# Optimization experiments

Hardware: AMD Instinct MI355X
Metric: run time of the kernel (lower is better)

Reference implementation:

```python
"""Hybrid streaming-encoder trunk: DEPTH sandwich-normed residual layers.

Even layers: one combined input projection whose columns are split between
  (A) a short gated convolution mixer  y_A = B * dwconv3(C * h_A)  (causal, width 3)
  (B) gated linear attention (GLA) with a low-rank data-dependent forget gate,
      computed chunkwise (CHUNK frames) with a forward recurrence over chunks.
  Outputs of A and B are concatenated and sent through one output projection.
Odd layers: (C) Conformer convolution module (pointwise+GLU -> causal depthwise
  conv width 31 -> LayerNorm -> swish -> pointwise).
Every layer: dense squared-ReLU MLP (hidden 4*D_MODEL).
Every sub-layer: x <- x + RMSNorm_post(f(RMSNorm_pre(x))).

Input  x: (BATCH, SEQ, D_MODEL) float32
Output   : (BATCH, SEQ, D_MODEL)
"""
import jax, jax.numpy as jnp
from jax import lax

D_MODEL = 1024
BATCH = 1
SEQ = 16384
DEPTH = 4

CHUNK = 64
SC_WIDTH = D_MODEL // 2
SC_KERNEL = 3
GLA_HEADS = 4
GLA_DK = D_MODEL // 2 // GLA_HEADS
GLA_DV = D_MODEL // GLA_HEADS
GLA_RANK = 16
GLA_GATE_NORM = 16.0
CF_KERNEL = 31
MLP_HIDDEN = 4 * D_MODEL
EPS = 1e-6

GLA_KEY = GLA_HEADS * GLA_DK
GLA_VAL = GLA_HEADS * GLA_DV
AB_SPLIT = (SC_WIDTH, SC_WIDTH, SC_WIDTH, GLA_KEY, GLA_KEY, GLA_VAL, GLA_VAL, GLA_RANK)
AB_IN = sum(AB_SPLIT)
AB_MIX = SC_WIDTH + GLA_VAL


def rms_norm(x, g):
    xf = x.astype(jnp.float32)
    y = xf * lax.rsqrt(jnp.mean(jnp.square(xf), axis=-1, keepdims=True) + EPS)
    return (y * g.astype(jnp.float32)).astype(x.dtype)


def layer_norm(x, g, b):
    xf = x.astype(jnp.float32)
    mu = jnp.mean(xf, axis=-1, keepdims=True)
    xc = xf - mu
    y = xc * lax.rsqrt(jnp.mean(jnp.square(xc), axis=-1, keepdims=True) + EPS)
    return (y * g.astype(jnp.float32) + b.astype(jnp.float32)).astype(x.dtype)


def causal_depthwise_conv(x, w):
    K, C = w.shape
    return lax.conv_general_dilated(
        x, w[:, None, :].astype(x.dtype), window_strides=(1,), padding=[(K - 1, 0)],
        dimension_numbers=('NWC', 'WIO', 'NWC'), feature_group_count=C)


def split_cols(z, sizes):
    idx, acc = [], 0
    for s in sizes[:-1]:
        acc += s
        idx.append(acc)
    return jnp.split(z, idx, axis=-1)


def gla_chunked(q, k, v, gk, g_out, norm_g):
    """Gated linear attention. q,k,gk: (B,T,GLA_KEY); v,g_out: (B,T,GLA_VAL).
    S_t = diag(alpha_t) S_{t-1} + k_t^T v_t ; o_t = q_t S_t, computed per chunk."""
    B, T, _ = q.shape
    N = T // CHUNK
    out_dtype = v.dtype

    def heads(t, d):
        return t.reshape(B, N, CHUNK, GLA_HEADS, d).transpose(1, 0, 3, 2, 4).astype(jnp.float32)

    qh = heads(q, GLA_DK) * (GLA_DK ** -0.5)
    kh = heads(k, GLA_DK)
    vh = heads(v, GLA_DV)
    gh = heads(jax.nn.log_sigmoid(gk.astype(jnp.float32)) / GLA_GATE_NORM, GLA_DK)
    causal = jnp.tril(jnp.ones((CHUNK, CHUNK), dtype=bool))[None, None, :, :, None]

    def body(S, inp):
        qc, kc, vc, gc = inp
        b = jnp.cumsum(gc, axis=2)
        b_last = b[:, :, -1, :]
        o_inter = jnp.einsum('bhik,bhkv->bhiv', qc * jnp.exp(b), S)
        diff = b[:, :, :, None, :] - b[:, :, None, :, :]
        decay = jnp.where(causal, jnp.exp(jnp.minimum(diff, 0.0)), 0.0)
        attn = jnp.einsum('bhik,bhijk,bhjk->bhij', qc, decay, kc)
        o = o_inter + jnp.einsum('bhij,bhjv->bhiv', attn, vc)
        S_new = S * jnp.exp(b_last)[..., None] + jnp.einsum(
            'bhjk,bhjv->bhkv', kc * jnp.exp(b_last[:, :, None, :] - b), vc)
        return S_new, o

    S0 = jnp.zeros((B, GLA_HEADS, GLA_DK, GLA_DV), jnp.float32)
    _, o = lax.scan(body, S0, (qh, kh, vh, gh))
    o = o.transpose(1, 0, 3, 2, 4).reshape(B, T, GLA_HEADS, GLA_DV)
    o = rms_norm(o, norm_g) * jax.nn.silu(g_out.astype(jnp.float32).reshape(B, T, GLA_HEADS, GLA_DV))
    return o.reshape(B, T, GLA_VAL).astype(out_dtype)


def shortconv_gla_mixer(h, w_in, w_gk2, b_gk2, w_sc, gla_norm_g, w_out):
    z = h @ w_in
    sc_x, sc_b, sc_c, q, k, v, g_out, gk_lr = split_cols(z, AB_SPLIT)
    y_a = sc_b * causal_depthwise_conv(sc_c * sc_x, w_sc)
    gk = gk_lr @ w_gk2 + b_gk2
    y_b = gla_chunked(q, k, v, gk, g_out, gla_norm_g)
    return jnp.concatenate([y_a, y_b], axis=-1) @ w_out


def conformer_conv(h, w_pw1, b_pw1, w_dw, b_dw, ln_g, ln_b, w_pw2, b_pw2):
    u = h @ w_pw1 + b_pw1
    u1, u2 = jnp.split(u, 2, axis=-1)
    u = u1 * jax.nn.sigmoid(u2)
    d = causal_depthwise_conv(u, w_dw) + b_dw
    d = jax.nn.silu(layer_norm(d, ln_g, ln_b))
    return d @ w_pw2 + b_pw2


def setup_inputs(seed: int = 0) -> dict:
    key = jax.random.key(seed)
    ks = iter(jax.random.split(key, 32))
    ne = (DEPTH + 1) // 2
    no = DEPTH // 2
    D = D_MODEL

    def nrm(shape, scale):
        return jax.random.normal(next(ks), shape, jnp.float32) * scale

    def gain(shape):
        return 1.0 + nrm(shape, 0.02)

    return {
        "x": nrm((BATCH, SEQ, D), 1.0),
        "norm_mix_pre": gain((DEPTH, D)),
        "norm_mix_post": gain((DEPTH, D)),
        "norm_mlp_pre": gain((DEPTH, D)),
        "norm_mlp_post": gain((DEPTH, D)),
        "ab_w_in": nrm((ne, D, AB_IN), D ** -0.5),
        "gla_w_gk2": nrm((ne, GLA_RANK, GLA_KEY), GLA_RANK ** -0.5),
        "gla_b_gk2": nrm((ne, GLA_KEY), 0.01),
        "sc_w_conv": nrm((ne, SC_KERNEL, SC_WIDTH), SC_KERNEL ** -0.5),
        "gla_norm_g": gain((ne, GLA_DV)),
        "ab_w_out": nrm((ne, AB_MIX, D), AB_MIX ** -0.5),
        "cf_w_pw1": nrm((no, D, 2 * D), D ** -0.5),
        "cf_b_pw1": nrm((no, 2 * D), 0.01),
        "cf_w_dw": nrm((no, CF_KERNEL, D), CF_KERNEL ** -0.5),
        "cf_b_dw": nrm((no, D), 0.01),
        "cf_ln_g": gain((no, D)),
        "cf_ln_b": nrm((no, D), 0.01),
        "cf_w_pw2": nrm((no, D, D), D ** -0.5),
        "cf_b_pw2": nrm((no, D), 0.01),
        "mlp_w1": nrm((DEPTH, D, MLP_HIDDEN), D ** -0.5),
        "mlp_w2": nrm((DEPTH, MLP_HIDDEN, D), MLP_HIDDEN ** -0.5),
    }


def reference(x, norm_mix_pre, norm_mix_post, norm_mlp_pre, norm_mlp_post,
              ab_w_in, gla_w_gk2, gla_b_gk2, sc_w_conv, gla_norm_g, ab_w_out,
              cf_w_pw1, cf_b_pw1, cf_w_dw, cf_b_dw, cf_ln_g, cf_ln_b, cf_w_pw2, cf_b_pw2,
              mlp_w1, mlp_w2):
    for layer in range(DEPTH):
        i = layer // 2
        h = rms_norm(x, norm_mix_pre[layer])
        if layer % 2 == 0:
            y = shortconv_gla_mixer(h, ab_w_in[i], gla_w_gk2[i], gla_b_gk2[i],
                                    sc_w_conv[i], gla_norm_g[i], ab_w_out[i])
        else:
            y = conformer_conv(h, cf_w_pw1[i], cf_b_pw1[i], cf_w_dw[i], cf_b_dw[i],
                               cf_ln_g[i], cf_ln_b[i], cf_w_pw2[i], cf_b_pw2[i])
        x = x + rms_norm(y, norm_mix_post[layer])
        h = rms_norm(x, norm_mlp_pre[layer])
        y = jnp.square(jax.nn.relu(h @ mlp_w1[layer])) @ mlp_w2[layer]
        x = x + rms_norm(y, norm_mlp_post[layer])
    return x
```

## Files before the change

kernel.hip:

```cpp
#include <hip/hip_runtime.h>
#include <cstdio>
#include <cstdint>
namespace pg8 {
#define PG8_LAS __attribute__((address_space(3)))
typedef unsigned short bf16_t;
typedef short bf16x8 __attribute__((ext_vector_type(8)));
typedef float f32x4 __attribute__((ext_vector_type(4)));
typedef unsigned u32x4 __attribute__((ext_vector_type(4)));
constexpr int BM = 256, BK = 64, HALF = 128, HTB = HALF * BK * 2  , STAGE_BYTES = 8 * HTB, NXCD = 8, WGM = 8;

__host__ __device__ __forceinline__ int lds_byte(int r, int c) { const int st = (r >> 4) * 2 + (c >> 5), rr = r & 15, cc = c & 31, ob = rr * 64 + cc * 2; return st * 1024 + (ob ^ (((ob >> 9) & 1) << 5)); }
__host__ __device__ __forceinline__ void stage_rc(int b, int& R, int& C) { const int st = b / 1024, sb = b % 1024, swz = sb ^ (((sb >> 9) & 1) << 5); R = (st >> 1) * 16 + swz / 64; C = (st & 1) * 32 + (swz % 64) / 2; }
__host__ __device__ __forceinline__ int perm32(int rho) { const int n = rho >> 4, i = rho & 15; return 8 * (i >> 2) + 4 * n + (i & 3); }

struct Unit { int pm, pn; };
struct Gemm { const bf16_t* A; const bf16_t* Bt; int M, N, K; };

struct StaticOrder {
    int nM, nN, nwg, G, c;
    __host__ __device__ void init(int M, int N, int G_, int c_) { nM = M / BM; nN = N / BM; nwg = nM * nN; G = G_; c = c_; }
    __host__ __device__ bool next(int i, Unit& u) const {
        const long L = (long)i * G + c; if (L >= nwg) return false;
        int wgid = (int)L; { const int q = nwg / NXCD, r = nwg % NXCD, xcd = wgid % NXCD, off = wgid / NXCD; wgid = (xcd < r ? xcd * (q + 1) : r * (q + 1) + (xcd - r) * q) + off; }
        const int nig = WGM * nN, gid = wgid / nig, fm = gid * WGM, gsz = (nM - fm) < WGM ? (nM - fm) : WGM;
// ... 147 lines not shown
        const char* nA = has_next ? (const char*)g.A + (size_t)nxt.pm * tstep : cA; const char* nB = has_next ? (const char*)g.Bt + (size_t)nxt.pn * tstep : cB;
        for (int t = 0; t < nt; t += 2) {
            const bool last = (t == nt - 2);
            const char* a1 = cA + (size_t)(t + 1) * kstep;
            const char* a2 = last ? nA : cA + (size_t)(t + 2) * kstep; const char* b2 = last ? nB : cB + (size_t)(t + 2) * kstep;
            const char* a3 = a2 + kstep; const char* b3 = b2 + kstep;
            if (last && has_next) S.a_ready(nxt);
            if constexpr (SP2) {
            PG8_LDB(B0, 0, 0); PG8_LDB(B1, 0, 1); PG8_SCHED; PG8_LDA(At, 0, 0); PG8_STAGE(PG8_SA(1, 1), a1 + hstep, voffA);
            PG8_WAIT_V(8); PG8_WAIT_L(0); PG8_BAR; PG8_MMA(0, 0, At, B0); PG8_MMA(0, 1, At, B1); PG8_BAR; PG8_SCHED;
            PG8_LDA(At, 0, 1); PG8_STAGE(PG8_SB(0, 0), b2, voffB); PG8_STAGE(PG8_SB(0, 1), b2 + hstep, voffB); PG8_STAGE(PG8_SA(0, 0), a2, voffA);
            PG8_WAIT_V(8); PG8_WAIT_L(0); PG8_BAR; PG8_MMA(1, 0, At, B0); PG8_MMA(1, 1, At, B1); PG8_BAR; PG8_SCHED;
            PG8_LDB(B0, 1, 0); PG8_LDB(B1, 1, 1); PG8_SCHED; PG8_LDA(At, 1, 0); PG8_STAGE(PG8_SA(0, 1), a2 + hstep, voffA);
            PG8_WAIT_V(8); PG8_WAIT_L(0); PG8_BAR; PG8_MMA(0, 0, At, B0); PG8_MMA(0, 1, At, B1); PG8_BAR; PG8_SCHED;
            PG8_LDA(At, 1, 1); PG8_STAGE(PG8_SB(1, 0), b3, voffB); PG8_STAGE(PG8_SB(1, 1), b3 + hstep, voffB); PG8_STAGE(PG8_SA(1, 0), a3, voffA);
            PG8_WAIT_V(8); PG8_WAIT_L(0); PG8_BAR; PG8_MMA(1, 0, At, B0); PG8_MMA(1, 1, At, B1); PG8_BAR; PG8_SCHED;
            } else {
            PG8_LDB(B0, 0, 0); PG8_SCHED; PG8_LDA(At, 0, 0); PG8_STAGE(PG8_SA(1, 1), a1 + hstep, voffA);
            PG8_WAIT_L(8); PG8_BAR; PG8_WAIT_L(0); PG8_MMA(0, 0, At, B0); PG8_BAR; PG8_SCHED;
            PG8_LDB(B1, 0, 1); PG8_STAGE(PG8_SB(0, 0), b2, voffB);
            PG8_BAR; PG8_WAIT_L(0); PG8_MMA(0, 1, At, B1); PG8_BAR;
            PG8_LDA(At, 0, 1); PG8_STAGE(PG8_SA(0, 0), a2, voffA);
            PG8_BAR; PG8_WAIT_L(0); PG8_MMA(1, 0, At, B0); PG8_BAR; PG8_SCHED;
            PG8_STAGE(PG8_SB(0, 1), b2 + hstep, voffB);
            PG8_WAIT_V(6); PG8_BAR; PG8_MMA(1, 1, At, B1); PG8_BAR;
            PG8_LDB(B0, 1, 0); PG8_SCHED; PG8_LDA(At, 1, 0); PG8_STAGE(PG8_SA(0, 1), a2 + hstep, voffA);
            PG8_WAIT_L(8); PG8_BAR; PG8_WAIT_L(0); PG8_MMA(0, 0, At, B0); PG8_BAR; PG8_SCHED;
            PG8_LDB(B1, 1, 1); PG8_STAGE(PG8_SB(1, 0), b3, voffB);
            PG8_BAR; PG8_WAIT_L(0); PG8_MMA(0, 1, At, B1); PG8_BAR;
            PG8_LDA(At, 1, 1); PG8_STAGE(PG8_SA(1, 0), a3, voffA);
            PG8_BAR; PG8_WAIT_L(0); PG8_MMA(1, 0, At, B0); PG8_BAR; PG8_SCHED;
            PG8_STAGE(PG8_SB(1, 1), b3 + hstep, voffB);
            PG8_WAIT_V(6); PG8_BAR; PG8_MMA(1, 1, At, B1); PG8_BAR;
            }
        }
        if constexpr (ALIGN_EPI) { if (wr == 0) PG8_BAR; }
        if constexpr (!Epi::AFTER_DRAIN) { E(acc, cur, wr, wc, fr, fq); S.done(cur); }
        if (!has_next) break;
#pragma unroll
        for (int a = 0; a < 2; ++a)
#pragma unroll
            for (int b = 0; b < 2; ++b)
#pragma unroll
                for (int m = 0; m < 4; ++m)
#pragma unroll
                    for (int n = 0; n < 2; ++n) acc[a][b][m][n] = (f32x4){0.f, 0.f, 0.f, 0.f};
        cur = nxt; cA = nA; cB = nB; ++ui;
        if constexpr (ALIGN_EPI) { if (wr == 1) PG8_BAR; }
    }
    PG8_WAIT_V(0);
    if constexpr (!ALIGN_EPI) { if (wr == 0) PG8_BAR; }
    PG8_BAR;
    if constexpr (Epi::AFTER_DRAIN) { E.fused(acc, cur, wr, wc, fr, fq, lds, wid, lane); S.done(cur); }
#undef PG8_SA
#undef PG8_SB
#undef PG8_STAGE
#undef PG8_LDA
#undef PG8_LDB
#undef PG8_MMA
#undef PG8_WAIT_V
#undef PG8_WAIT_L
#undef PG8_BAR
#undef PG8_SCHED
}
}
#include <hip/hip_cooperative_groups.h>
namespace cg = cooperative_groups;
#define LAS __attribute__((address_space(3)))
typedef unsigned short bf16;
typedef float f32x4 __attribute__((ext_vector_type(4)));
typedef float f32x2 __attribute__((ext_vector_type(2)));
typedef short bf16x8 __attribute__((ext_vector_type(8)));
typedef unsigned u32x4 __attribute__((ext_vector_type(4)));
typedef unsigned u32x2 __attribute__((ext_vector_type(2)));

constexpr int T = 16384, D = 1024, DEPTH = 4, FF = 4096;
constexpr int ZLD = 4608, ZN = 4864, ABIN = 4624, MIXLD = 1536;
constexpr int ZSX = 0, ZSB = 512, ZSC = 1024, ZQ = 1536, ZK = 2048, ZV = 2560, ZG = 3584;
constexpr float EPS = 1e-6f;
constexpr int NWAVES = 8, NTHR = 512;
constexpr int LDS_BYTES = 147456;
constexpr size_t MiB = 1u << 20;
constexpr size_t WS_DEC = 0;
constexpr size_t WS_BAR = 512 * 1024;
constexpr size_t WS_W = 1 * MiB;
constexpr size_t WS_H = 30 * MiB;
constexpr size_t WS_BIG = 62 * MiB;
constexpr size_t WS_GK = 254 * MiB;
constexpr size_t WS_END = 255 * MiB;
constexpr size_t WO_MIX1 = 0;
constexpr size_t WO_MIX2_E = (size_t)ZN * D;
constexpr size_t WO_MIX2_O = (size_t)2048 * D;
constexpr size_t WO_W1 = (size_t)ZN * D + (size_t)D * MIXLD;
constexpr size_t WO_W2 = WO_W1 + (size_t)FF * D;
static_assert(WS_W + (WO_W2 + (size_t)FF * D) * 2 <= WS_H, "weights fit");

__device__ __forceinline__ int tid_l() { int t = threadIdx.x; asm volatile("" : "+v"(t)); return t; }
__device__ __forceinline__ float bf2f(unsigned b) { return __uint_as_float(b << 16); }
__device__ __forceinline__ unsigned pkbf(float lo, float hi) { return pg8::cvt_pk_bf16(lo, hi); }
__device__ __forceinline__ float wave_sum(float v) {
#pragma unroll
    for (int o = 1; o < 64; o <<= 1) v += __shfl_xor(v, o);
    return v;
}

template <int MODE>
__device__ __forceinline__ void transpose_item(const float* W, int K, int N, bf16* WT, LAS float* scr, int item, int lane) {
    const int nblk = (N + 31) / 32, kb = item / nblk, nb = item % nblk, k0 = 64 * kb, n0 = 32 * nb;
    const bool ok = (n0 + (lane & 31)) < N;
#pragma unroll 8
    for (int i = 0; i < 32; ++i) { const int kk = 2 * i + (lane >> 5); scr[kk * 33 + (lane & 31)] = ok ? W[(size_t)(k0 + kk) * N + n0 + (lane & 31)] : 0.f; }
    asm volatile("s_waitcnt lgkmcnt(0)" ::: "memory");
    int d0 = n0;
    if (MODE == 1) { const int half = n0 >> 10, c0 = n0 & 1023; d0 = ((c0 >> 7) << 8) + (half << 7) + (c0 & 127); }
    const int c = lane & 7;
#pragma unroll
    for (int j = 0; j < 4; ++j) { const int n = (lane >> 3) + 8 * j; const LAS float* s = scr + (8 * c) * 33 + n;
        u32x4 o; o.x = pkbf(s[0 * 33], s[1 * 33]); o.y = pkbf(s[2 * 33], s[3 * 33]); o.z = pkbf(s[4 * 33], s[5 * 33]); o.w = pkbf(s[6 * 33], s[7 * 33]);
        *(u32x4*)(WT + (size_t)(d0 + n) * K + k0 + 8 * c) = o; }
    asm volatile("s_waitcnt lgkmcnt(0)" ::: "memory");
}

struct Args { const float* in[21]; float* out; unsigned char* ws; int ph_lo, ph_hi; };
__device__ __forceinline__ const float* inp(int i) { const __attribute__((address_space(4))) char* kp = (const __attribute__((address_space(4))) char*)__builtin_amdgcn_kernarg_segment_ptr(); asm volatile("" : "+s"(kp)); return *(const float* const __attribute__((address_space(4)))*)(kp + 8 * i); }

__device__ __forceinline__ void convert_layer(unsigned char* wsp, int l, LAS unsigned char* lds, int gw, int NGW, int wave, int lane) {
    LAS float* scr = (LAS float*)(lds + wave * 8704);
    bf16* Wb = (bf16*)(wsp + WS_W);
    const int i2 = l >> 1;
    const float* w1 = inp(19) + (size_t)l * D * FF; const float* w2 = inp(20) + (size_t)l * FF * D;
    constexpr int I_W1 = (D / 64) * (FF / 32), I_W2 = (FF / 64) * (D / 32);
    if ((l & 1) == 0) {
        const float* win = inp(5) + (size_t)i2 * D * ABIN; const float* wout = inp(10) + (size_t)i2 * MIXLD * D;
        constexpr int I_IN = (D / 64) * ((ABIN + 31) / 32), I_OUT = (MIXLD / 64) * (D / 32);
        constexpr int NIT = I_IN + I_OUT + I_W1 + I_W2;
        for (int it = gw; it < NIT; it += NGW) { int r = it;
            if (r < I_IN) { transpose_item<0>(win, D, ABIN, Wb + WO_MIX1, scr, r, lane); continue; } r -= I_IN;
            if (r < I_OUT) { transpose_item<0>(wout, MIXLD, D, Wb + WO_MIX2_E, scr, r, lane); continue; } r -= I_OUT;
            if (r < I_W1) { transpose_item<0>(w1, D, FF, Wb + WO_W1, scr, r, lane); continue; } r -= I_W1;
            transpose_item<0>(w2, FF, D, Wb + WO_W2, scr, r, lane); }
        u32x4* pz = (u32x4*)(Wb + WO_MIX1 + (size_t)4640 * D); const int nz = (ZN - 4640) * D / 8;
        for (int i = gw * 64 + lane; i < nz; i += NGW * 64) pz[i] = (u32x4){0u, 0u, 0u, 0u};
    } else {
        const float* pw1 = inp(11) + (size_t)i2 * D * 2048; const float* pw2 = inp(17) + (size_t)i2 * D * D;
        constexpr int I_P1 = (D / 64) * (2048 / 32), I_P2 = (D / 64) * (D / 32);
        constexpr int NIT = I_P1 + I_P2 + I_W1 + I_W2;
        for (int it = gw; it < NIT; it += NGW) { int r = it;
            if (r < I_P1) { transpose_item<1>(pw1, D, 2048, Wb + WO_MIX1, scr, r, lane); continue; } r -= I_P1;
            if (r < I_P2) { transpose_item<0>(pw2, D, D, Wb + WO_MIX2_O, scr, r, lane); continue; } r -= I_P2;
            if (r < I_W1) { transpose_item<0>(w1, D, FF, Wb + WO_W1, scr, r, lane); continue; } r -= I_W1;
            transpose_item<0>(w2, FF, D, Wb + WO_W2, scr, r, lane); }
    }
}

template <bool HAS_Y, bool HAS_XD, bool HAS_PRE>
__device__ __forceinline__ void norm_rows(const float* y, const float* xs, float* xd, const float* gpost, const float* gpre, bf16* h, int gw, int NGW, int lane) {
    for (int row = gw; row < T; row += NGW) {
        const f32x4* xr = (const f32x4*)(xs + (size_t)row * D) + lane;
        f32x4 xv[4];
#pragma unroll
        for (int j = 0; j < 4; ++j) xv[j] = xr[64 * j];
        if (HAS_Y) {
            const f32x4* yr = (const f32x4*)(y + (size_t)row * D) + lane; f32x4 yv[4]; float s = 0.f;
#pragma unroll
            for (int j = 0; j < 4; ++j) { yv[j] = yr[64 * j]; s += (yv[j].x * yv[j].x + yv[j].y * yv[j].y) + (yv[j].z * yv[j].z + yv[j].w * yv[j].w); }
            const float r = 1.f / sqrtf(wave_sum(s) * (1.f / D) + EPS);
#pragma unroll
            for (int j = 0; j < 4; ++j) { const f32x4 g = ((const f32x4*)gpost)[64 * j + lane]; xv[j] = xv[j] + yv[j] * r * g; }
        }
        if (HAS_XD) { f32x4* xo = (f32x4*)(xd + (size_t)row * D) + lane;
#pragma unroll
            for (int j = 0; j < 4; ++j) xo[64 * j] = xv[j]; }
        if (HAS_PRE) {
            float s = 0.f;
#pragma unroll
            for (int j = 0; j < 4; ++j) s += (xv[j].x * xv[j].x + xv[j].y * xv[j].y) + (xv[j].z * xv[j].z + xv[j].w * xv[j].w);
            const float r = 1.f / sqrtf(wave_sum(s) * (1.f / D) + EPS);
            u32x2* ho = (u32x2*)(h + (size_t)row * D) + lane;
#pragma unroll
            for (int j = 0; j < 4; ++j) { const f32x4 g = ((const f32x4*)gpre)[64 * j + lane]; const f32x4 v = xv[j] * r * g; u32x2 w; w.x = pkbf(v.x, v.y); w.y = pkbf(v.z, v.w); ho[64 * j] = w; }
        }
    }
}

constexpr int G_QD = 0, G_KD = 17408, G_KLT = 34816, G_VT = 53248, G_P = 90112, G_SEG = 99328, G_EBL = 101376, G_SS = 101888;
#define MFMA16(a, b, c) __builtin_amdgcn_mfma_f32_16x16x32_bf16(a, b, c, 0, 0, 0)
template <bool OUT>
__device__ __forceinline__ void gla_unit(int unit, const bf16* z, const float* gklr, const float* wgk2, const float* bgk2, const float* normg, float* E, float* DEC, bf16* mix, LAS unsigned char* lds) {
    const int tid = tid_l(), lane = tid & 63, w = __builtin_amdgcn_readfirstlane(tid >> 6), r = lane & 15, q = lane >> 4;
    const int g = unit >> 2, h = unit & 3;
    const int k = tid & 127, seg = tid >> 7, hk = h * 128 + k;
    const int vv = tid & 255, jh = tid >> 8;
    f32x4 S[8][2];
    float* Eu = E + (size_t)unit * 32768 + (size_t)w * 4096 + lane;
    if (OUT) {
#pragma unroll
        for (int mt = 0; mt < 8; ++mt)
#pragma unroll
            for (int nt = 0; nt < 2; ++nt)
#pragma unroll
                for (int i = 0; i < 4; ++i) S[mt][nt][i] = Eu[((mt * 2 + nt) * 4 + i) * 64];
    } else {
#pragma unroll
        for (int mt = 0; mt < 8; ++mt)
#pragma unroll
            for (int nt = 0; nt < 2; ++nt) S[mt][nt] = (f32x4){0.f, 0.f, 0.f, 0.f};
    }
    float bsum = 0.f;
    LAS float* SEG = (LAS float*)(lds + G_SEG); LAS float* EBL = (LAS float*)(lds + G_EBL); LAS float* SSQ = (LAS float*)(lds + G_SS);
    for (int ch = 0; ch < 4; ++ch) {
        const int t0 = g * 256 + ch * 64;
        int zofs = 0; asm volatile("" : "+v"(zofs));
        float w2r[16];
#pragma unroll
        for (int i = 0; i < 16; ++i) w2r[i] = wgk2[i * 512 + hk + zofs];
        const float bias = bgk2[hk + zofs];
        float b[16]; float run = 0.f;
#pragma unroll
        for (int jj = 0; jj < 16; ++jj) {
            const f32x4* gp = (const f32x4*)(gklr + (size_t)(t0 + seg * 16 + jj) * 16);
            const f32x4 g0 = gp[0], g1 = gp[1], g2 = gp[2], g3 = gp[3];
            float gv = bias;
            gv += g0.x * w2r[0] + g0.y * w2r[1] + g0.z * w2r[2] + g0.w * w2r[3];
            gv += g1.x * w2r[4] + g1.y * w2r[5] + g1.z * w2r[6] + g1.w * w2r[7];
            gv += g2.x * w2r[8] + g2.y * w2r[9] + g2.z * w2r[10] + g2.w * w2r[11];
            gv += g3.x * w2r[12] + g3.y * w2r[13] + g3.z * w2r[14] + g3.w * w2r[15];
            const float ls = -(fmaxf(-gv, 0.f) + log1pf(__expf(-fabsf(gv)))) * (1.f / 16.f);
            run += ls; b[jj] = run;
        }
        SEG[seg * 128 + k] = run;
        __syncthreads();
        float pre = 0.f, tot = 0.f;
#pragma unroll
        for (int s = 0; s < 4; ++s) { const float v = SEG[s * 128 + k]; tot += v; pre += (s < seg) ? v : 0.f; }
        if (seg == 0) { EBL[k] = __expf(tot); bsum += tot; }
        {
            unsigned klp[8];
#pragma unroll
            for (int jj = 0; jj < 16; jj += 2) {
                float kl2[2];
#pragma unroll
                for (int e = 0; e < 2; ++e) {
                    const int j = seg * 16 + jj + e; const bf16* zr = z + (size_t)(t0 + j) * ZLD; const float bb = b[jj + e] + pre;
                    const float kv = bf2f(zr[ZK + hk]);
                    kl2[e] = kv * __expf(tot - bb);
                    if (OUT) { const float qv = bf2f(zr[ZQ + hk]);
                        *(LAS bf16*)(lds + G_QD + (j * 136 + k) * 2) = (bf16)(pkbf(qv * 0.08838834764831845f * __expf(bb), 0.f) & 0xffffu);
                        *(LAS bf16*)(lds + G_KD + (j * 136 + k) * 2) = (bf16)(pkbf(kv * __expf(-bb), 0.f) & 0xffffu); }
                }
                klp[jj >> 1] = pkbf(kl2[0], kl2[1]);
            }
            LAS u32x4* kp = (LAS u32x4*)(lds + G_KLT + k * 144 + seg * 32);
            kp[0] = (u32x4){klp[0], klp[1], klp[2], klp[3]}; kp[1] = (u32x4){klp[4], klp[5], klp[6], klp[7]};
        }
        {
            const bf16* zv = z + (size_t)(t0 + jh * 32) * ZLD + ZV + h * 256 + vv;
            unsigned vp[16];
#pragma unroll
            for (int jj = 0; jj < 32; jj += 2) vp[jj >> 1] = (unsigned)zv[(size_t)jj * ZLD] | ((unsigned)zv[(size_t)(jj + 1) * ZLD] << 16);
            LAS u32x4* vpp = (LAS u32x4*)(lds + G_VT + vv * 144 + jh * 64);
#pragma unroll
            for (int i = 0; i < 4; ++i) vpp[i] = (u32x4){vp[4 * i], vp[4 * i + 1], vp[4 * i + 2], vp[4 * i + 3]};
        }
        __syncthreads();
        if (OUT) {
            const int jt = w >> 1;
#pragma unroll
            for (int ii = 0; ii < 2; ++ii) {
                const int it = (w & 1) * 2 + ii;
                f32x4 pa = (f32x4){0.f, 0.f, 0.f, 0.f};
                if (jt <= it) {
#pragma unroll
                    for (int s = 0; s < 4; ++s) {
                        const bf16x8 A = *(const LAS bf16x8*)(lds + G_KD + ((16 * jt + r) * 136 + 32 * s + 8 * q) * 2);
                        const bf16x8 B = *(const LAS bf16x8*)(lds + G_QD + ((16 * it + r) * 136 + 32 * s + 8 * q) * 2);
                        pa = MFMA16(A, B, pa);
                    }
                    const int i_ = 16 * it + r;
#pragma unroll
                    for (int e = 0; e < 4; ++e) { const int j_ = 16 * jt + 4 * q + e; if (j_ > i_) pa[e] = 0.f; }
                }
                u32x2 pw; pw.x = pkbf(pa[0], pa[1]); pw.y = pkbf(pa[2], pa[3]);
                *(LAS u32x2*)(lds + G_P + ((16 * it + r) * 72 + 16 * jt + 4 * q) * 2) = pw;
            }
            __syncthreads();
        }
        bf16x8 Bv[2][2];
#pragma unroll
        for (int s2 = 0; s2 < 2; ++s2)
#pragma unroll
            for (int nt = 0; nt < 2; ++nt) Bv[s2][nt] = *(const LAS bf16x8*)(lds + G_VT + ((32 * w + 16 * nt + r) * 72 + 32 * s2 + 8 * q) * 2);
        f32x4 o[4][2];
        if (OUT) {
#pragma unroll
            for (int mt = 0; mt < 4; ++mt)
#pragma unroll
                for (int nt = 0; nt < 2; ++nt) o[mt][nt] = (f32x4){0.f, 0.f, 0.f, 0.f};
#pragma unroll
            for (int s = 0; s < 4; ++s) {
                bf16x8 Sb[2];
#pragma unroll
                for (int nt = 0; nt < 2; ++nt) {
                    u32x4 t; t.x = pkbf(S[2 * s][nt][0], S[2 * s][nt][1]); t.y = pkbf(S[2 * s][nt][2], S[2 * s][nt][3]);
                    t.z = pkbf(S[2 * s + 1][nt][0], S[2 * s + 1][nt][1]); t.w = pkbf(S[2 * s + 1][nt][2], S[2 * s + 1][nt][3]);
                    Sb[nt] = __builtin_bit_cast(bf16x8, t);
                }
#pragma unroll
                for (int mt = 0; mt < 4; ++mt) {
                    const u32x2 lo = *(const LAS u32x2*)(lds + G_QD + ((16 * mt + r) * 136 + 32 * s + 4 * q) * 2);
                    const u32x2 hi = *(const LAS u32x2*)(lds + G_QD + ((16 * mt + r) * 136 + 32 * s + 16 + 4 * q) * 2);
                    const bf16x8 A = __builtin_bit_cast(bf16x8, (u32x4){lo.x, lo.y, hi.x, hi.y});
#pragma unroll
                    for (int nt = 0; nt < 2; ++nt) o[mt][nt] = MFMA16(A, Sb[nt], o[mt][nt]);
                }
            }
#pragma unroll
            for (int s2 = 0; s2 < 2; ++s2)
#pragma unroll
                for (int mt = 0; mt < 4; ++mt) {
                    const bf16x8 A = *(const LAS bf16x8*)(lds + G_P + ((16 * mt + r) * 72 + 32 * s2 + 8 * q) * 2);
#pragma unroll
                    for (int nt = 0; nt < 2; ++nt) o[mt][nt] = MFMA16(A, Bv[s2][nt], o[mt][nt]);
                }
        }
#pragma unroll
        for (int mt = 0; mt < 8; ++mt) {
            const f32x4 eb = *(const LAS f32x4*)(lds + G_EBL + (16 * mt + 4 * q) * 4);
#pragma unroll
            for (int nt = 0; nt < 2; ++nt) S[mt][nt] = S[mt][nt] * eb;
#pragma unroll
            for (int s2 = 0; s2 < 2; ++s2) {
                const bf16x8 A = *(const LAS bf16x8*)(lds + G_KLT + ((16 * mt + r) * 72 + 32 * s2 + 8 * q) * 2);
#pragma unroll
                for (int nt = 0; nt < 2; ++nt) S[mt][nt] = MFMA16(A, Bv[s2][nt], S[mt][nt]);
            }
        }
        if (OUT) {
#pragma unroll
            for (int mt = 0; mt < 4; ++mt)
#pragma unroll
                for (int e = 0; e < 4; ++e) {
                    float s = o[mt][0][e] * o[mt][0][e] + o[mt][1][e] * o[mt][1][e];
                    s += __shfl_xor(s, 1); s += __shfl_xor(s, 2); s += __shfl_xor(s, 4); s += __shfl_xor(s, 8);
                    if (r == 0) SSQ[(16 * mt + 4 * q + e) * 8 + w] = s;
                }
            __syncthreads();
            const float ng0 = normg[32 * w + r], ng1 = normg[32 * w + 16 + r];
#pragma unroll
            for (int mt = 0; mt < 4; ++mt)
#pragma unroll
                for (int e = 0; e < 4; ++e) {
                    const int i_ = 16 * mt + 4 * q + e;
                    const f32x4 sa = *(const LAS f32x4*)(lds + G_SS + i_ * 32), sb = *(const LAS f32x4*)(lds + G_SS + i_ * 32 + 16);
                    const float tot2 = ((sa.x + sa.y) + (sa.z + sa.w)) + ((sb.x + sb.y) + (sb.z + sb.w));
                    const float rs = 1.f / sqrtf(tot2 * (1.f / 256.f) + EPS);
                    const bf16* zg = z + (size_t)(t0 + i_) * ZLD + ZG + h * 256 + 32 * w + r;
                    bf16* mo = mix + (size_t)(t0 + i_) * MIXLD + 512 + h * 256 + 32 * w + r;
                    const float ga = bf2f(zg[0]), gb = bf2f(zg[16]);
                    const float va = o[mt][0][e] * rs * ng0 * ga * __builtin_amdgcn_rcpf(1.f + __expf(-ga));
                    const float vb = o[mt][1][e] * rs * ng1 * gb * __builtin_amdgcn_rcpf(1.f + __expf(-gb));
                    const unsigned pv = pkbf(va, vb);
                    mo[0] = (bf16)(pv & 0xffffu); mo[16] = (bf16)(pv >> 16);
                }
        }
        __syncthreads();
    }
    if (!OUT) {
#pragma unroll
        for (int mt = 0; mt < 8; ++mt)
#pragma unroll
            for (int nt = 0; nt < 2; ++nt)
#pragma unroll
                for (int i = 0; i < 4; ++i) Eu[((mt * 2 + nt) * 4 + i) * 64] = S[mt][nt][i];
        if (seg == 0) DEC[unit * 128 + k] = __expf(bsum);
    }
}

__device__ __forceinline__ void shortconv(const bf16* z, const float* wsc, bf16* mix, int gtid, int gthreads) {
    for (int idx = gtid; idx < T * 256; idx += gthreads) {
        const int t = idx >> 8, c = (idx & 255) * 2;
        float a0 = 0.f, a1 = 0.f;
#pragma unroll
        for (int j = 0; j < 3; ++j) { const int tt = t - 2 + j;
            if (tt >= 0) { const bf16* zr = z + (size_t)tt * ZLD; const unsigned x2 = *(const unsigned*)(zr + ZSX + c), c2 = *(const unsigned*)(zr + ZSC + c);
                const f32x2 wj = *(const f32x2*)(wsc + j * 512 + c);
                a0 += wj.x * (bf2f(x2 & 0xffffu) * bf2f(c2 & 0xffffu)); a1 += wj.y * (bf2f(x2 >> 16) * bf2f(c2 >> 16)); } }
        const unsigned b2 = *(const unsigned*)(z + (size_t)t * ZLD + ZSB + c);
        *(unsigned*)(mix + (size_t)t * MIXLD + c) = pkbf(bf2f(b2 & 0xffffu) * a0, bf2f(b2 >> 16) * a1);
    }
}

__device__ __forceinline__ void gla_scan(float* E, const float* DEC, int gtid, int gthreads) {
    for (int e = gtid; e < 4 * 32768; e += gthreads) {
        const int h = e >> 15, rem = e & 32767, rr = (rem >> 6) & 63, ln = rem & 63;
        const int k = 16 * (rr >> 3) + 4 * (ln >> 4) + (rr & 3);
        float s = 0.f;
#pragma unroll 8
        for (int g = 0; g < 64; ++g) { float* p = E + (size_t)(g * 4 + h) * 32768 + rem; const float tmp = *p; *p = s; s = DEC[(g * 4 + h) * 128 + k] * s + tmp; }
    }
}

__device__ __forceinline__ void conv_phase(const bf16* u, const float* wdw, const float* bdw, const float* lng, const float* lnb, bf16* dout, LAS unsigned char* lds, int G, int bid) {
    const int tid = tid_l(), lane = tid & 63, w = tid >> 6;
    LAS unsigned* UL = (LAS unsigned*)lds;
    LAS f32x2* RED = (LAS f32x2*)(lds + 126976);
    LAS f32x2* STAT = (LAS f32x2*)(lds + 126976 + 2048);
    float w0[31], w1[31];
#pragma unroll
    for (int j = 0; j < 31; ++j) { const f32x2 t = *(const f32x2*)(wdw + j * 1024 + 2 * tid); w0[j] = t.x; w1[j] = t.y; }
    const f32x2 bd = *(const f32x2*)(bdw + 2 * tid), lg = *(const f32x2*)(lng + 2 * tid), lb = *(const f32x2*)(lnb + 2 * tid);
    for (int tile = bid; tile < T / 32; tile += G) {
        const int t0 = tile * 32;
        for (int i = tid; i < 62 * 128; i += NTHR) { const int rr = i >> 7, cc = i & 127, t = t0 - 30 + rr;
            u32x4 v = (u32x4){0u, 0u, 0u, 0u}; if (t >= 0) v = *(const u32x4*)(u + (size_t)t * D + cc * 8);
            *(LAS u32x4*)(lds + rr * 2048 + cc * 16) = v; }
        __syncthreads();
#pragma unroll 1
        for (int sub = 0; sub < 2; ++sub) {
            float d0[16], d1[16];
#pragma unroll
            for (int tt = 0; tt < 16; ++tt) { d0[tt] = bd.x; d1[tt] = bd.y; }
            const LAS unsigned* ULs = UL + sub * 16 * 512 + tid;
#pragma unroll
            for (int rr = 0; rr < 46; ++rr) {
                const unsigned uu = ULs[rr * 512]; const float ua = bf2f(uu & 0xffffu), ub = bf2f(uu >> 16);
#pragma unroll
                for (int tt = 0; tt < 16; ++tt) { if (rr - tt >= 0 && rr - tt <= 30) { d0[tt] += w0[rr - tt] * ua; d1[tt] += w1[rr - tt] * ub; } }
                if ((rr & 7) == 7) __builtin_amdgcn_sched_barrier(0);
            }
#pragma unroll
            for (int tt = 0; tt < 16; ++tt) {
                float s1 = d0[tt] + d1[tt], s2 = d0[tt] * d0[tt] + d1[tt] * d1[tt];
                s1 = wave_sum(s1); s2 = wave_sum(s2);
                if (lane == 0) RED[tt * 8 + w] = (f32x2){s1, s2};
            }
            __syncthreads();
            if (tid < 16) { float s1 = 0.f, s2 = 0.f;
#pragma unroll
                for (int i = 0; i < 8; ++i) { const f32x2 t = RED[tid * 8 + i]; s1 += t.x; s2 += t.y; }
                const float mean = s1 * (1.f / D); const float var = fmaxf(s2 * (1.f / D) - mean * mean, 0.f);
                STAT[tid] = (f32x2){mean, 1.f / sqrtf(var + EPS)}; }
            __syncthreads();
#pragma unroll
            for (int tt = 0; tt < 16; ++tt) {
                const f32x2 st = STAT[tt];
                const float a = (d0[tt] - st.x) * st.y * lg.x + lb.x, b = (d1[tt] - st.x) * st.y * lg.y + lb.y;
// ... 8 lines not shown
#define XB_TMO      128
#define XB_XCNT(j)  (256  + 64 * (j))
#define XB_XSUB(j)  (1280 + 64 * (j))
#define XB_XGEN(j)  (2304 + 64 * (j))
#define XB_TOP      3328
#define XB_TOPGEN   3392
#define XCD_BAR_WORDS 3456
#define XB_SPIN_CAP (1u << 18)

__device__ __forceinline__ unsigned xb_ld(unsigned* p)              { return __hip_atomic_load(p, __ATOMIC_RELAXED, __HIP_MEMORY_SCOPE_AGENT); }
__device__ __forceinline__ unsigned xb_add(unsigned* p, unsigned v) { return __hip_atomic_fetch_add(p, v, __ATOMIC_RELAXED, __HIP_MEMORY_SCOPE_AGENT); }
__device__ __forceinline__ unsigned xb_xcc_id() { return (unsigned)__builtin_amdgcn_s_getreg((3 << 11) | 20) & 0xFu; }
#define XB_SPIN(cond, bar) do { unsigned _sp = 0; while (cond) { __builtin_amdgcn_s_sleep(1); \
    if ((++_sp & 255u) == 0u) { if (xb_ld(&(bar)[XB_TMO])) break; if (_sp > XB_SPIN_CAP) { atomicAdd(&(bar)[XB_TMO], 1u); break; } } } } while (0)

struct XcdBarrier {
    unsigned* bar; unsigned x;
    volatile LAS unsigned* st;
};

__device__ __forceinline__ XcdBarrier xcd_barrier_post(unsigned* bar, volatile LAS unsigned* st) {
    XcdBarrier b; b.bar = bar; b.x = xb_xcc_id(); b.st = st;
    if (threadIdx.x == 0) (void)xb_add(&bar[XB_XCNT(b.x)], 1u);
    return b;
}
__device__ __forceinline__ void xcd_barrier_complete(unsigned* bar, unsigned x, unsigned& nloc, unsigned& nx) {
    const unsigned G = gridDim.x * gridDim.y * gridDim.z;
    unsigned sum, cnt, mine, sp = 0u;
    for (;;) {
        sum = 0u; cnt = 0u; mine = 0u;
#pragma unroll
        for (unsigned j = 0; j < 16; ++j) { const unsigned c = xb_ld(&bar[XB_XCNT(j)]); sum += c; cnt += (c > 0u) ? 1u : 0u; mine = (j == x) ? c : mine; }
        if (sum == G) break;
        __builtin_amdgcn_s_sleep(1);
        if ((++sp & 255u) == 0u) { if (xb_ld(&bar[XB_TMO])) break; if (sp > XB_SPIN_CAP) { atomicAdd(&bar[XB_TMO], 1u); break; } }
    }
    nloc = mine > 0u ? mine : 1u; nx = cnt > 0u ? cnt : 1u;
}

__device__ __forceinline__ void xcd_barrier(const XcdBarrier& b) {
    asm volatile("s_waitcnt vmcnt(0)" ::: "memory");
    __syncthreads();
    if (threadIdx.x == 0) {
        unsigned* bar = b.bar;
        __builtin_amdgcn_s_waitcnt(0);
        unsigned nloc = b.st[0], nx = b.st[1];
        if (nloc == 0u) { xcd_barrier_complete(bar, b.x, nloc, nx); b.st[0] = nloc; b.st[1] = nx; }
        const unsigned old = xb_add(&bar[XB_XSUB(b.x)], 1u);
        const unsigned gen = old / nloc;
        if (old + 1u == (gen + 1u) * nloc) {
            __builtin_amdgcn_fence(__ATOMIC_RELEASE, "agent");
            asm volatile("s_waitcnt vmcnt(0)" ::: "memory");
            const unsigned og = xb_add(&bar[XB_TOP], 1u);
            const unsigned tg = og / nx;
            if (og + 1u == (tg + 1u) * nx) xb_add(&bar[XB_TOPGEN], 1u);
            else XB_SPIN(xb_ld(&bar[XB_TOPGEN]) == tg, bar);
            __builtin_amdgcn_fence(__ATOMIC_ACQUIRE, "agent");
            xb_add(&bar[XB_XGEN(b.x)], 1u);
            asm volatile("s_waitcnt vmcnt(0)" ::: "memory");
        } else {
            XB_SPIN(xb_ld(&bar[XB_XGEN(b.x)]) == gen, bar);
            __builtin_amdgcn_fence(__ATOMIC_ACQUIRE, "agent");
            asm volatile("s_waitcnt vmcnt(0)" ::: "memory");
        }
    }
    __syncthreads();
}

__global__ void __launch_bounds__(NTHR, 2) trunk_fwd(Args a) {
    extern __shared__ __attribute__((aligned(16))) unsigned char lds_raw[];
    LAS unsigned char* lds = (LAS unsigned char*)lds_raw;
    cg::grid_group grid = cg::this_grid();
    { volatile LAS unsigned* st0 = (volatile LAS unsigned*)(lds + LDS_BYTES - 16); if (threadIdx.x < 4) st0[threadIdx.x] = 0u; }
    __syncthreads();
    const XcdBarrier xbar = xcd_barrier_post((unsigned*)(a.ws + WS_BAR), (volatile LAS unsigned*)(lds + LDS_BYTES - 16));
    const int G0 = gridDim.x;
#define IDS int bid = blockIdx.x; asm volatile("" : "+s"(bid)); const int tid = tid_l(), lane = tid & 63, wave = __builtin_amdgcn_readfirstlane(tid >> 6), gw = bid * NWAVES + wave, gtid = bid * NTHR + tid; (void)lane; (void)gw; (void)gtid;
    unsigned char* ws = a.ws; float* const xout = a.out;
#define Wb ((bf16*)(wsl + WS_W))
#define Hb ((bf16*)(wsl + WS_H))
#define Eb ((float*)(wsl + WS_H))
#define DEC ((float*)(wsl + WS_DEC))
#define GK ((float*)(wsl + WS_GK))
#define big (wsl + WS_BIG)
#define Z ((bf16*)big)
#define MIX ((bf16*)(big + 144 * MiB))
#define U ((bf16*)big)
#define Dd ((bf16*)(big + 32 * MiB))
#define Ab ((bf16*)big)
#define ymlp ((float*)(big + 128 * MiB))
#define ymix ((float*)(big + ((l & 1) ? 64 * MiB : 0)))
#ifndef PH_LO
#define PH_LO 0
#endif
#ifndef PH_HI
#define PH_HI 33
#endif
    constexpr int lo = PH_LO, hi = PH_HI;
    int ph = 0;
#define PH_BEGIN if (ph >= lo && ph < hi) { IDS unsigned char* wsl = ws; asm volatile("" : "+s"(wsl)); int G = G0; asm volatile("" : "+s"(G)); const int NGW = G * NWAVES, gthreads = G * NTHR; (void)NGW; (void)gthreads;
#define PH_END   if (ph + 1 < hi) { if (ph == lo) grid.sync(); else xcd_barrier(xbar); } } ++ph;

    PH_BEGIN
        convert_layer(wsl, 0, lds, gw, NGW, wave, lane);
        norm_rows<false, false, true>(nullptr, inp(0), nullptr, nullptr, inp(1), Hb, gw, NGW, lane);
    PH_END

    for (int l = 0; l < DEPTH; ++l) {
        const int i2 = l >> 1;
        const bool first = (l == 0);
        if ((l & 1) == 0) {
            PH_BEGIN
                pg8::Gemm g{Hb, Wb + WO_MIX1, T, ZN, D}; pg8::StaticOrder S; S.init(T, ZN, G, bid);
                pg8::EpiZ E{Z, GK};
                pg8::gemm_phase<pg8::EpiZ, pg8::StaticOrder, true, true>(lds, g, S, E);
            PH_END
            PH_BEGIN
                for (int un = bid; un < 256; un += G)
                    gla_unit<false>(un, Z, GK, inp(6) + (size_t)i2 * 16 * 512, inp(7) + (size_t)i2 * 512, inp(9) + (size_t)i2 * 256, Eb, DEC, MIX, lds);
                shortconv(Z, inp(8) + (size_t)i2 * 3 * 512, MIX, gtid, gthreads);
            PH_END
            PH_BEGIN
                gla_scan(Eb, DEC, gtid, gthreads);
            PH_END
            PH_BEGIN
                for (int un = bid; un < 256; un += G)
                    gla_unit<true>(un, Z, GK, inp(6) + (size_t)i2 * 16 * 512, inp(7) + (size_t)i2 * 512, inp(9) + (size_t)i2 * 256, Eb, DEC, MIX, lds);
            PH_END
            PH_BEGIN
                pg8::Gemm g{MIX, Wb + WO_MIX2_E, T, D, MIXLD}; pg8::StaticOrder S; S.init(T, D, G, bid);
                pg8::EpiF32<false> E{ymix, D, nullptr};
                pg8::gemm_phase<pg8::EpiF32<false>, pg8::StaticOrder, false, true>(lds, g, S, E);
            PH_END
        } else {
            PH_BEGIN
                pg8::Gemm g{Hb, Wb + WO_MIX1, T, 2048, D}; pg8::StaticOrder S; S.init(T, 2048, G, bid);
                pg8::EpiGLU E{U, inp(12) + (size_t)i2 * 2048};
                pg8::gemm_phase<pg8::EpiGLU, pg8::StaticOrder, true, true>(lds, g, S, E);
            PH_END
            PH_BEGIN
                conv_phase(U, inp(13) + (size_t)i2 * 31 * D, inp(14) + (size_t)i2 * D, inp(15) + (size_t)i2 * D, inp(16) + (size_t)i2 * D, Dd, lds, G, bid);
            PH_END
            PH_BEGIN
                pg8::Gemm g{Dd, Wb + WO_MIX2_O, T, D, D}; pg8::StaticOrder S; S.init(T, D, G, bid);
                pg8::EpiF32<true> E{ymix, D, inp(18) + (size_t)i2 * D};
                pg8::gemm_phase<pg8::EpiF32<true>, pg8::StaticOrder, false, true>(lds, g, S, E);
            PH_END
        }
        PH_BEGIN
            norm_rows<true, true, true>(ymix, first ? inp(0) : xout, xout, inp(2) + (size_t)l * D, inp(3) + (size_t)l * D, Hb, gw, NGW, lane);
        PH_END
        PH_BEGIN
            pg8::Gemm g{Hb, Wb + WO_W1, T, FF, D}; pg8::StaticOrder S; S.init(T, FF, G, bid);
            pg8::EpiRelu2 E{Ab, FF};
            pg8::gemm_phase<pg8::EpiRelu2, pg8::StaticOrder, true, true>(lds, g, S, E);
        PH_END
        PH_BEGIN
            pg8::Gemm g{Ab, Wb + WO_W2, T, D, FF}; pg8::StaticOrder S; S.init(T, D, G, bid);
            pg8::EpiF32<false> E{ymlp, D, nullptr};
            pg8::gemm_phase<pg8::EpiF32<false>, pg8::StaticOrder, false, true>(lds, g, S, E);
        PH_END
        PH_BEGIN
            if (l + 1 < DEPTH) convert_layer(wsl, l + 1, lds, gw, NGW, wave, lane);
            if (l + 1 < DEPTH) norm_rows<true, true, true>(ymlp, xout, xout, inp(4) + (size_t)l * D, inp(1) + (size_t)(l + 1) * D, Hb, gw, NGW, lane);
            else norm_rows<true, true, false>(ymlp, xout, xout, inp(4) + (size_t)l * D, nullptr, Hb, gw, NGW, lane);
        PH_END
    }
}

extern "C" void kernel_launch(void* const* d_in, const int* in_sizes, int n_in, void* d_out, int out_size, void* d_ws, size_t ws_size, hipStream_t stream) {
    static int grid = 0;
    if (grid == 0) {
        if (n_in != 21 || out_size != T * D || ws_size < WS_END) { fprintf(stderr, "kernel_launch: unexpected shapes (n_in %d out %d ws %zu)\n", n_in, out_size, ws_size); grid = -1; return; }
        int dev = 0, cus = 0, per_cu = 0;
        hipGetDevice(&dev); hipDeviceGetAttribute(&cus, hipDeviceAttributeMultiprocessorCount, dev);
        if (hipFuncSetAttribute((const void*)trunk_fwd, hipFuncAttributeMaxDynamicSharedMemorySize, LDS_BYTES) != hipSuccess) { fprintf(stderr, "kernel_launch: hipFuncSetAttribute failed\n"); grid = -1; return; }
        if (hipOccupancyMaxActiveBlocksPerMultiprocessor(&per_cu, (const void*)trunk_fwd, NTHR, LDS_BYTES) != hipSuccess || per_cu < 1) { fprintf(stderr, "kernel_launch: occupancy query failed (%d)\n", per_cu); (void)hipGetLastError(); per_cu = 1; }
        grid = cus * per_cu; if (grid > 256) grid = 256;
    }
    if (grid < 0) return;
    Args a{};
    for (int i = 0; i < 21; ++i) a.in[i] = (const float*)d_in[i];
    a.out = (float*)d_out; a.ws = (unsigned char*)d_ws; a.ph_lo = 0; a.ph_hi = 33;
    if (hipMemsetAsync((char*)d_ws + WS_BAR, 0, 16384, stream) != hipSuccess) { fprintf(stderr, "kernel_launch: memset failed\n"); return; }
    void* args[] = {&a};
    hipError_t e = hipLaunchCooperativeKernel((const void*)trunk_fwd, dim3(grid), dim3(NTHR), args, LDS_BYTES, stream);
    if (e != hipSuccess) fprintf(stderr, "cooperative launch failed: %s (grid %d)\n", hipGetErrorString(e), grid);
}
```

Baseline: 2.962 ms.

## Cache GLA gate decays and prescaled q/k from first pass for output pass

The first GLA pass now writes the decay-scaled q and k back into the Z buffer in place and stores per-chunk block decays to a new global workspace. The output pass reuses these instead of recomputing the low-rank gate, softplus and cumulative sums, and loads q/k/gate tiles into LDS with vectorised copies. The gated output is staged in LDS and written to the mix buffer as coalesced 16-byte stores. Thread-to-k mapping is made wave-uniform, and log1pf is swapped for the faster __logf, which may shift accuracy slightly. The cost is extra global writes in the first pass and a dependency on Z being mutated in place.

```diff
diff --git a/kernel.hip b/kernel.hip
--- a/kernel.hip
+++ b/kernel.hip
@@ -253,7 +253,8 @@
 constexpr int LDS_BYTES = 147456;
 constexpr size_t MiB = 1u << 20;
 constexpr size_t WS_DEC = 0;
-constexpr size_t WS_BAR = 512 * 1024;
+constexpr size_t WS_BAR = 128 * 1024;
+constexpr size_t WS_EBL = 256 * 1024;
 constexpr size_t WS_W = 1 * MiB;
 constexpr size_t WS_H = 30 * MiB;
 constexpr size_t WS_BIG = 62 * MiB;
@@ -354,14 +355,14 @@
     }
 }
 
-constexpr int G_QD = 0, G_KD = 17408, G_KLT = 34816, G_VT = 53248, G_P = 90112, G_SEG = 99328, G_EBL = 101376, G_SS = 101888;
+constexpr int G_QD = 0, G_KD = 17408, G_KLT = 34816, G_VT = 53248, G_P = 90112, G_SEG = 99328, G_EBL = 101376, G_SS = 101888, G_GT = 103936;
 #define MFMA16(a, b, c) __builtin_amdgcn_mfma_f32_16x16x32_bf16(a, b, c, 0, 0, 0)
 template <bool OUT>
-__device__ __forceinline__ void gla_unit(int unit, const bf16* z, const float* gklr, const float* wgk2, const float* bgk2, const float* normg, float* E, float* DEC, bf16* mix, LAS unsigned char* lds) {
+__device__ __forceinline__ void gla_unit(int unit, bf16* z, const float* gklr, const float* wgk2, const float* bgk2, const float* normg, float* E, float* DEC, float* EBLG, bf16* mix, LAS unsigned char* lds) {
     const int tid = tid_l(), lane = tid & 63, w = __builtin_amdgcn_readfirstlane(tid >> 6), r = lane & 15, q = lane >> 4;
     const int g = unit >> 2, h = unit & 3;
-    const int k = tid & 127, seg = tid >> 7, hk = h * 128 + k;
-    const int vv = tid & 255, jh = tid >> 8;
+    const int seg = w >> 1, k = (w & 1) * 64 + lane, hk = h * 128 + k;
+    const int vv = tid & 255, jh = w >> 2;
     f32x4 S[8][2];
     float* Eu = E + (size_t)unit * 32768 + (size_t)w * 4096 + lane;
     if (OUT) {
@@ -380,46 +381,63 @@
     float bsum = 0.f;
     LAS float* SEG = (LAS float*)(lds + G_SEG); LAS float* EBL = (LAS float*)(lds + G_EBL); LAS float* SSQ = (LAS float*)(lds + G_SS);
     for (int ch = 0; ch < 4; ++ch) {
-        const int t0 = g * 256 + ch * 64;
-        int zofs = 0; asm volatile("" : "+v"(zofs));
-        float w2r[16];
-#pragma unroll
-        for (int i = 0; i < 16; ++i) w2r[i] = wgk2[i * 512 + hk + zofs];
-        const float bias = bgk2[hk + zofs];
-        float b[16]; float run = 0.f;
-#pragma unroll
-        for (int jj = 0; jj < 16; ++jj) {
-            const f32x4* gp = (const f32x4*)(gklr + (size_t)(t0 + seg * 16 + jj) * 16);
-            const f32x4 g0 = gp[0], g1 = gp[1], g2 = gp[2], g3 = gp[3];
-            float gv = bias;
-            gv += g0.x * w2r[0] + g0.y * w2r[1] + g0.z * w2r[2] + g0.w * w2r[3];
-            gv += g1.x * w2r[4] + g1.y * w2r[5] + g1.z * w2r[6] + g1.w * w2r[7];
-            gv += g2.x * w2r[8] + g2.y * w2r[9] + g2.z * w2r[10] + g2.w * w2r[11];
-            gv += g3.x * w2r[12] + g3.y * w2r[13] + g3.z * w2r[14] + g3.w * w2r[15];
-            const float ls = -(fmaxf(-gv, 0.f) + log1pf(__expf(-fabsf(gv)))) * (1.f / 16.f);
-            run += ls; b[jj] = run;
-        }
-        SEG[seg * 128 + k] = run;
-        __syncthreads();
-        float pre = 0.f, tot = 0.f;
-#pragma unroll
-        for (int s = 0; s < 4; ++s) { const float v = SEG[s * 128 + k]; tot += v; pre += (s < seg) ? v : 0.f; }
-        if (seg == 0) { EBL[k] = __expf(tot); bsum += tot; }
-        {
+        const int t0 = g * 256 + ch * 64, cgl = g * 4 + ch;
+        if (!OUT) {
+            int zofs = 0; asm volatile("" : "+v"(zofs));
+            float w2r[16];
+#pragma unroll
+            for (int i = 0; i < 16; ++i) w2r[i] = wgk2[i * 512 + hk + zofs];
+            const float bias = bgk2[hk + zofs];
+            float b[16]; float run = 0.f;
+#pragma unroll
+            for (int jj = 0; jj < 16; ++jj) {
+                const f32x4* gp = (const f32x4*)(gklr + (size_t)(t0 + seg * 16 + jj) * 16);
+                const f32x4 g0 = gp[0], g1 = gp[1], g2 = gp[2], g3 = gp[3];
+                float gv = bias;
+                gv += g0.x * w2r[0] + g0.y * w2r[1] + g0.z * w2r[2] + g0.w * w2r[3];
+                gv += g1.x * w2r[4] + g1.y * w2r[5] + g1.z * w2r[6] + g1.w * w2r[7];
+                gv += g2.x * w2r[8] + g2.y * w2r[9] + g2.z * w2r[10] + g2.w * w2r[11];
+                gv += g3.x * w2r[12] + g3.y * w2r[13] + g3.z * w2r[14] + g3.w * w2r[15];
+                const float ls = -(fmaxf(-gv, 0.f) + __logf(1.f + __expf(-fabsf(gv)))) * (1.f / 16.f);
+                run += ls; b[jj] = run;
+            }
+            SEG[seg * 128 + k] = run;
+            __syncthreads();
+            float pre = 0.f, tot = 0.f;
+#pragma unroll
+            for (int s = 0; s < 4; ++s) { const float v = SEG[s * 128 + k]; tot += v; pre += (s < seg) ? v : 0.f; }
+            if (seg == 0) { const float eb = __expf(tot); EBL[k] = eb; EBLG[cgl * 512 + hk] = eb; bsum += tot; }
             unsigned klp[8];
 #pragma unroll
             for (int jj = 0; jj < 16; jj += 2) {
                 float kl2[2];
 #pragma unroll
                 for (int e = 0; e < 2; ++e) {
-                    const int j = seg * 16 + jj + e; const bf16* zr = z + (size_t)(t0 + j) * ZLD; const float bb = b[jj + e] + pre;
-                    const float kv = bf2f(zr[ZK + hk]);
+                    bf16* zr = z + (size_t)(t0 + seg * 16 + jj + e) * ZLD; const float bb = b[jj + e] + pre;
+                    const float kv = bf2f(zr[ZK + hk]), qv = bf2f(zr[ZQ + hk]);
                     kl2[e] = kv * __expf(tot - bb);
-                    if (OUT) { const float qv = bf2f(zr[ZQ + hk]);
-                        *(LAS bf16*)(lds + G_QD + (j * 136 + k) * 2) = (bf16)(pkbf(qv * 0.08838834764831845f * __expf(bb), 0.f) & 0xffffu);
-                        *(LAS bf16*)(lds + G_KD + (j * 136 + k) * 2) = (bf16)(pkbf(kv * __expf(-bb), 0.f) & 0xffffu); }
+                    zr[ZQ + hk] = (bf16)(pkbf(qv * 0.08838834764831845f * __expf(bb), 0.f) & 0xffffu);
+                    zr[ZK + hk] = (bf16)(pkbf(kv * __expf(-bb), 0.f) & 0xffffu);
                 }
                 klp[jj >> 1] = pkbf(kl2[0], kl2[1]);
+            }
+            LAS u32x4* kp = (LAS u32x4*)(lds + G_KLT + k * 144 + seg * 32);
+            kp[0] = (u32x4){klp[0], klp[1], klp[2], klp[3]}; kp[1] = (u32x4){klp[4], klp[5], klp[6], klp[7]};
+        } else {
+#pragma unroll
+            for (int i = 0; i < 4; ++i) { const int c = tid + 512 * i, row = c >> 5, c16 = c & 31;
+                *(LAS u32x4*)(lds + G_GT + row * 528 + c16 * 16) = *(const u32x4*)(z + (size_t)(t0 + row) * ZLD + ZG + h * 256 + c16 * 8); }
+#pragma unroll
+            for (int i = 0; i < 2; ++i) { const int c = tid + 512 * i, row = c >> 4, c16 = c & 15; const bf16* zr = z + (size_t)(t0 + row) * ZLD + h * 128 + c16 * 8;
+                *(LAS u32x4*)(lds + G_QD + row * 272 + c16 * 16) = *(const u32x4*)(zr + ZQ);
+                *(LAS u32x4*)(lds + G_KD + row * 272 + c16 * 16) = *(const u32x4*)(zr + ZK); }
+            const float eb = EBLG[cgl * 512 + hk];
+            if (seg == 0) EBL[k] = eb;
+            unsigned klp[8];
+#pragma unroll
+            for (int jj = 0; jj < 16; jj += 2) {
+                const bf16* zr = z + (size_t)(t0 + seg * 16 + jj) * ZLD + ZK + hk;
+                klp[jj >> 1] = pkbf(bf2f(zr[0]) * eb, bf2f(zr[ZLD]) * eb);
             }
             LAS u32x4* kp = (LAS u32x4*)(lds + G_KLT + k * 144 + seg * 32);
             kp[0] = (u32x4){klp[0], klp[1], klp[2], klp[3]}; kp[1] = (u32x4){klp[4], klp[5], klp[6], klp[7]};
@@ -525,14 +543,17 @@
                     const f32x4 sa = *(const LAS f32x4*)(lds + G_SS + i_ * 32), sb = *(const LAS f32x4*)(lds + G_SS + i_ * 32 + 16);
                     const float tot2 = ((sa.x + sa.y) + (sa.z + sa.w)) + ((sb.x + sb.y) + (sb.z + sb.w));
                     const float rs = 1.f / sqrtf(tot2 * (1.f / 256.f) + EPS);
-                    const bf16* zg = z + (size_t)(t0 + i_) * ZLD + ZG + h * 256 + 32 * w + r;
-                    bf16* mo = mix + (size_t)(t0 + i_) * MIXLD + 512 + h * 256 + 32 * w + r;
-                    const float ga = bf2f(zg[0]), gb = bf2f(zg[16]);
+                    LAS bf16* gp = (LAS bf16*)(lds + G_GT + i_ * 528 + (32 * w + r) * 2);
+                    const float ga = bf2f(gp[0]), gb = bf2f(gp[16]);
                     const float va = o[mt][0][e] * rs * ng0 * ga * __builtin_amdgcn_rcpf(1.f + __expf(-ga));
                     const float vb = o[mt][1][e] * rs * ng1 * gb * __builtin_amdgcn_rcpf(1.f + __expf(-gb));
                     const unsigned pv = pkbf(va, vb);
-                    mo[0] = (bf16)(pv & 0xffffu); mo[16] = (bf16)(pv >> 16);
+                    gp[0] = (bf16)(pv & 0xffffu); gp[16] = (bf16)(pv >> 16);
                 }
+            __syncthreads();
+#pragma unroll
+            for (int i = 0; i < 4; ++i) { const int c = tid + 512 * i, row = c >> 5, c16 = c & 31;
+                *(u32x4*)(mix + (size_t)(t0 + row) * MIXLD + 512 + h * 256 + c16 * 8) = *(const LAS u32x4*)(lds + G_GT + row * 528 + c16 * 16); }
         }
         __syncthreads();
     }
@@ -707,6 +728,7 @@
 #define Eb ((float*)(wsl + WS_H))
 #define DEC ((float*)(wsl + WS_DEC))
 #define GK ((float*)(wsl + WS_GK))
+#define EBLG ((float*)(wsl + WS_EBL))
 #define big (wsl + WS_BIG)
 #define Z ((bf16*)big)
 #define MIX ((bf16*)(big + 144 * MiB))
@@ -742,7 +764,7 @@
             PH_END
             PH_BEGIN
                 for (int un = bid; un < 256; un += G)
-                    gla_unit<false>(un, Z, GK, inp(6) + (size_t)i2 * 16 * 512, inp(7) + (size_t)i2 * 512, inp(9) + (size_t)i2 * 256, Eb, DEC, MIX, lds);
+                    gla_unit<false>(un, Z, GK, inp(6) + (size_t)i2 * 16 * 512, inp(7) + (size_t)i2 * 512, inp(9) + (size_t)i2 * 256, Eb, DEC, EBLG, MIX, lds);
                 shortconv(Z, inp(8) + (size_t)i2 * 3 * 512, MIX, gtid, gthreads);
             PH_END
             PH_BEGIN
@@ -750,7 +772,7 @@
             PH_END
             PH_BEGIN
                 for (int un = bid; un < 256; un += G)
-                    gla_unit<true>(un, Z, GK, inp(6) + (size_t)i2 * 16 * 512, inp(7) + (size_t)i2 * 512, inp(9) + (size_t)i2 * 256, Eb, DEC, MIX, lds);
+                    gla_unit<true>(un, Z, GK, inp(6) + (size_t)i2 * 16 * 512, inp(7) + (size_t)i2 * 512, inp(9) + (size_t)i2 * 256, Eb, DEC, EBLG, MIX, lds);
             PH_END
             PH_BEGIN
                 pg8::Gemm g{MIX, Wb + WO_MIX2_E, T, D, MIXLD}; pg8::StaticOrder S; S.init(T, D, G, bid);
```

Result: faster. 2.829 ms (-4.5%).
